# Kernel tuning notes

Measured on AMD Instinct MI355X. Metric: run time of the kernel, lower is better.

## Reference

```python
"""Hybrid streaming-encoder trunk: interleaved differential attention / chunkwise retention layers,
each wrapped in a Conformer-style macaron pair of half-step SwiGLU FFNs, with adaLN conditioning.

Inputs:
  x  (BATCH, SEQ, D_MODEL) float32   residual stream
  c  (BATCH, D_MODEL) float32        per-sequence conditioning vector
  plus per-layer parameters (see setup_inputs).
Output:
  (BATCH, SEQ, D_MODEL) float32

Layer i (pre-RMSNorm, adaLN shift/scale/gate from c, plain residual adds):
  x += 1/2 * g1 * SwiGLU_1(mod(norm(x)))
  x += g2 * Mixer_{i mod 2}(mod(norm(x)))     mixer 0 = differential attention + ALiBi,
                                              mixer 1 = multi-scale retention (chunkwise recurrent)
  x += 1/2 * g3 * SwiGLU_2(mod(norm(x)))
followed by one final RMSNorm. All mixers are chunk-causal with CHUNK = 64.
"""
import math
import jax, jax.numpy as jnp
from jax import lax

D_MODEL = 2048
BATCH = 4
SEQ = 4096
DEPTH = 2

CHUNK = 64
Q_BLOCK = 128
N_MIXERS = 2
N_MOD = 9
D_FF = 5632
EPS = 1e-5

DA_HEADS = 8
DA_HEAD_DIM = D_MODEL // (2 * DA_HEADS)
DA_V_DIM = 2 * DA_HEAD_DIM
DA_QKV_WIDTH = 2 * 2 * DA_HEADS * DA_HEAD_DIM + DA_HEADS * DA_V_DIM

RET_HEADS = 8
RET_QK_DIM = D_MODEL // RET_HEADS
RET_V_DIM = 2 * RET_QK_DIM
RET_V_WIDTH = RET_HEADS * RET_V_DIM
RET_PROJ_WIDTH = 2 * RET_HEADS * RET_QK_DIM + 2 * RET_V_WIDTH

N_DA_LAYERS = (DEPTH + 1) // 2
N_RET_LAYERS = DEPTH // 2


F32 = jnp.float32


def rms_norm(x, g):
    xf = x.astype(F32)
    y = xf * lax.rsqrt(jnp.mean(xf * xf, axis=-1, keepdims=True) + EPS)
    return (y * g.astype(F32)).astype(x.dtype)


def head_layer_norm(o, g):
    of = o.astype(F32)
    mu = jnp.mean(of, axis=-1, keepdims=True)
    d = of - mu
    y = d * lax.rsqrt(jnp.mean(d * d, axis=-1, keepdims=True) + EPS)
    return (y * g.astype(F32)).astype(o.dtype)


def modulate(h, shift, scale):
    return h * (1.0 + scale[:, None, :]) + shift[:, None, :]


def swiglu(h, w_in, w_out):
    a, b = jnp.split(h @ w_in, 2, axis=-1)
    return (jax.nn.silu(a) * b) @ w_out


def alibi_slopes(n_heads):
    return jnp.asarray([2.0 ** (-8.0 * (h + 1) / n_heads) for h in range(n_heads)], dtype=F32)


def diff_attention(h, w_qkv, lam, subln_g, w_o, lambda_init):
    """Differential attention with ALiBi and block-causal chunk mask. h (B,S,D)."""
    B, S, _ = h.shape
    H, d = DA_HEADS, DA_HEAD_DIM
    q, k, v = jnp.split(h @ w_qkv, [2 * H * d, 4 * H * d], axis=-1)
    q = q.reshape(B, S, H, 2, d) * (d ** -0.5)
    k = k.reshape(B, S, H, 2, d)
    v = v.reshape(B, S, H, DA_V_DIM)
    lf = lam.astype(F32)
    lam_val = jnp.exp(jnp.sum(lf[0] * lf[1])) - jnp.exp(jnp.sum(lf[2] * lf[3])) + lambda_init
    slopes = alibi_slopes(H)
    pos = jnp.arange(S)
    key_chunk = pos // CHUNK
    nb = S // Q_BLOCK
    qb = q.reshape(B, nb, Q_BLOCK, H, 2, d).transpose(1, 0, 2, 3, 4, 5)

    def block(args):
        q_blk, b_idx = args
        t = b_idx * Q_BLOCK + jnp.arange(Q_BLOCK)
        s = jnp.einsum("bqhnd,bkhnd->bhnqk", q_blk, k).astype(F32)
        dist = jnp.abs(t[:, None] - pos[None, :]).astype(F32)
        s = s - slopes[:, None, None, None] * dist[None, None]
        allowed = key_chunk[None, :] <= (t // CHUNK)[:, None]
        s = jnp.where(allowed, s, -jnp.inf)
        p = jax.nn.softmax(s, axis=-1)
        a = p[:, :, 0] - lam_val * p[:, :, 1]
        return jnp.einsum("bhqk,bkhe->bqhe", a.astype(v.dtype), v)

    o = lax.map(block, (qb, jnp.arange(nb)))
    o = o.transpose(1, 0, 2, 3, 4).reshape(B, S, H, DA_V_DIM)
    o = rms_norm(o, subln_g) * (1.0 - lambda_init)
    return o.reshape(B, S, H * DA_V_DIM) @ w_o


def retention(h, w_qkvg, gn_g, w_o):
    """Multi-scale retention, chunkwise-recurrent form, chunk-causal. h (B,S,D)."""
    B, S, _ = h.shape
    H, dk, dv, C = RET_HEADS, RET_QK_DIM, RET_V_DIM, CHUNK
    nc = S // C
    q, k, v, g = jnp.split(h @ w_qkvg, [H * dk, 2 * H * dk, 2 * H * dk + H * dv], axis=-1)
    q = q.astype(F32).reshape(B, nc, C, H, dk).transpose(1, 0, 3, 2, 4)
    k = (k.astype(F32) * (dk ** -0.5)).reshape(B, nc, C, H, dk).transpose(1, 0, 3, 2, 4)
    v = v.astype(F32).reshape(B, nc, C, H, dv).transpose(1, 0, 3, 2, 4)
    log_gamma = jnp.log(1.0 - 2.0 ** (-5.0 - jnp.arange(H, dtype=F32)))
    idx = jnp.arange(C, dtype=F32)
    inner_decay = jnp.exp(log_gamma[:, None, None] * jnp.abs(idx[:, None] - idx[None, :]))
    q_decay = jnp.exp(log_gamma[:, None] * idx[None, :])[..., None]
    k_decay = jnp.exp(log_gamma[:, None] * (C - idx)[None, :])[..., None]
    chunk_decay = jnp.exp(log_gamma * C)[:, None, None]

    def step(state, inp):
        qc, kc, vc = inp
        inner = jnp.einsum("bhid,bhjd->bhij", qc, kc) * inner_decay
        o = (jnp.einsum("bhij,bhje->bhie", inner, vc)
             + jnp.einsum("bhid,bhde->bhie", qc * q_decay, state))
        state = state * chunk_decay + jnp.einsum("bhjd,bhje->bhde", kc * k_decay, vc)
        return state, o

    state0 = jnp.zeros((B, H, dk, dv), F32)
    _, o = lax.scan(step, state0, (q, k, v))
    o = o.transpose(1, 0, 3, 2, 4).reshape(B, S, H, dv).astype(h.dtype)
    o = head_layer_norm(o, gn_g).reshape(B, S, H * dv)
    return (jax.nn.silu(g) * o) @ w_o


def setup_inputs(seed: int = 0) -> dict:
    key = jax.random.key(seed)
    ks = jax.random.split(key, 20)
    D, F = D_MODEL, D_FF
    nrm = lambda k, shape, s: jax.random.normal(k, shape, F32) * s
    return {
        "x": nrm(ks[0], (BATCH, SEQ, D), 1.0),
        "c": nrm(ks[1], (BATCH, D), 1.0),
        "ada_w": nrm(ks[2], (DEPTH, D, N_MOD * D), 0.5 * D ** -0.5),
        "ada_b": nrm(ks[3], (DEPTH, N_MOD * D), 0.02),
        "norm_g": 1.0 + nrm(ks[4], (DEPTH, 3, D), 0.02),
        "ffn_w_in": nrm(ks[5], (DEPTH, 2, D, 2 * F), D ** -0.5),
        "ffn_w_out": nrm(ks[6], (DEPTH, 2, F, D), F ** -0.5),
        "da_w_qkv": nrm(ks[7], (N_DA_LAYERS, D, DA_QKV_WIDTH), D ** -0.5),
        "da_lambda": nrm(ks[8], (N_DA_LAYERS, 4, DA_HEAD_DIM), 0.1),
        "da_subln_g": 1.0 + nrm(ks[9], (N_DA_LAYERS, DA_V_DIM), 0.02),
        "da_w_o": nrm(ks[10], (N_DA_LAYERS, DA_HEADS * DA_V_DIM, D), (DA_HEADS * DA_V_DIM) ** -0.5),
        "ret_w_qkvg": nrm(ks[11], (N_RET_LAYERS, D, RET_PROJ_WIDTH), D ** -0.5),
        "ret_gn_g": 1.0 + nrm(ks[12], (N_RET_LAYERS, RET_V_DIM), 0.02),
        "ret_w_o": nrm(ks[13], (N_RET_LAYERS, RET_V_WIDTH, D), RET_V_WIDTH ** -0.5),
        "final_g": 1.0 + nrm(ks[14], (D,), 0.02),
    }


def reference(x, c, ada_w, ada_b, norm_g, ffn_w_in, ffn_w_out, da_w_qkv, da_lambda, da_subln_g,
              da_w_o, ret_w_qkvg, ret_gn_g, ret_w_o, final_g):
    cs = jax.nn.silu(c)
    for i in range(DEPTH):
        mod = cs @ ada_w[i] + ada_b[i]
        sh1, sc1, g1, sh2, sc2, g2, sh3, sc3, g3 = jnp.split(mod, N_MOD, axis=-1)
        h = modulate(rms_norm(x, norm_g[i, 0]), sh1, sc1)
        x = x + 0.5 * g1[:, None, :] * swiglu(h, ffn_w_in[i, 0], ffn_w_out[i, 0])
        h = modulate(rms_norm(x, norm_g[i, 1]), sh2, sc2)
        j = i // N_MIXERS
        if i % N_MIXERS == 0:
            lambda_init = 0.8 - 0.6 * math.exp(-0.3 * i)
            y = diff_attention(h, da_w_qkv[j], da_lambda[j], da_subln_g[j], da_w_o[j], lambda_init)
        else:
            y = retention(h, ret_w_qkvg[j], ret_gn_g[j], ret_w_o[j])
        x = x + g2[:, None, :] * y
        h = modulate(rms_norm(x, norm_g[i, 2]), sh3, sc3)
        x = x + 0.5 * g3[:, None, :] * swiglu(h, ffn_w_in[i, 1], ffn_w_out[i, 1])
    return rms_norm(x, final_g)
```

## Files before the change

### kernel.hip

```cpp
#include <hip/hip_runtime.h>
#include <cstdio>
#include <cstdint>
#include <cmath>
namespace pg8 {
#define PG8_LAS __attribute__((address_space(3)))
typedef unsigned short bf16_t;
typedef short bf16x8 __attribute__((ext_vector_type(8)));
typedef float f32x4 __attribute__((ext_vector_type(4)));
typedef unsigned u32x4 __attribute__((ext_vector_type(4)));
constexpr int XS_PANEL = 32 * 16384 + 2048;
constexpr int BM = 256, BK = 64, HALF = 128, HTB = HALF * BK * 2  , STAGE_BYTES = 8 * HTB, NXCD = 8, WGM = 4;

__host__ __device__ __forceinline__ int lds_byte(int r, int c) { const int st = (r >> 4) * 2 + (c >> 5), rr = r & 15, cc = c & 31, ob = rr * 64 + cc * 2; return st * 1024 + (ob ^ (((ob >> 9) & 1) << 5)); }
__host__ __device__ __forceinline__ void stage_rc(int b, int& R, int& C) { const int st = b / 1024, sb = b % 1024, swz = sb ^ (((sb >> 9) & 1) << 5); R = (st >> 1) * 16 + swz / 64; C = (st & 1) * 32 + (swz % 64) / 2; }
__host__ __device__ __forceinline__ int perm32(int rho) { const int n = rho >> 4, i = rho & 15; return 8 * (i >> 2) + 4 * n + (i & 3); }

struct Unit { int pm, pn; };
struct Gemm { const bf16_t* A; const bf16_t* Bt; int M, N, K, lda, ldb, atiled; };

struct StaticOrder {
    int nM, nN, nwg, G, c;
    __host__ __device__ void init(int M, int N, int G_, int c_) { nM = M / BM; nN = N / BM; nwg = nM * nN; G = G_; c = c_; }
    __host__ __device__ bool next(int i, Unit& u) const {
        const long L = (long)i * G + c; if (L >= nwg) return false;
// ... 494 lines not shown
    for (int s = 0; s < 6; ++s) {
        const int layer = s / 3, j = s % 3;
        const bf16* Wt; int N;
        if (s == 1) { Wt = (const bf16*)(A_ws + WS_WQKV); N = NQKV; } else if (s == 4) { Wt = (const bf16*)(A_ws + WS_WQKVG); N = NPROJ; }
        else { const int f = (s == 0) ? 0 : (s == 2) ? 1 : (s == 3) ? 2 : 3; Wt = (const bf16*)(A_ws + WS_WIN + (size_t)f * WIN_BYTES); N = FF2; }
        float sh[4][32];
#pragma unroll
        for (int b = 0; b < 4; ++b)
#pragma unroll
            for (int jj = 0; jj < 4; ++jj) { const float* sp = A_mod + (size_t)(layer * NB + b) * NMOD + (3 * j) * DM + 8 * F.lane + 512 * jj;
                const f32x4 a = *(const f32x4*)sp, c = *(const f32x4*)(sp + 4);
                sh[b][8 * jj + 0] = a.x; sh[b][8 * jj + 1] = a.y; sh[b][8 * jj + 2] = a.z; sh[b][8 * jj + 3] = a.w; sh[b][8 * jj + 4] = c.x; sh[b][8 * jj + 5] = c.y; sh[b][8 * jj + 6] = c.z; sh[b][8 * jj + 7] = c.w; }
        for (int n = gw; n < N; n += NGW) {
            const bf16* wr = Wt + wt_off(n, 8 * (F.lane & 7), DM) + (size_t)(F.lane >> 3) * 16384;
            float a0 = 0.f, a1 = 0.f, a2 = 0.f, a3 = 0.f;
#pragma unroll
            for (int jj = 0; jj < 4; ++jj) { const v4u wv = *(const v4u*)(wr + (size_t)(8 * jj) * 16384);
                const float w0 = bflo(wv.x), w1 = bfhi(wv.x), w2 = bflo(wv.y), w3 = bfhi(wv.y), w4 = bflo(wv.z), w5 = bfhi(wv.z), w6 = bflo(wv.w), w7 = bfhi(wv.w);
#define PRE_DOT(acc, b) acc += w0 * sh[b][8 * jj] + w1 * sh[b][8 * jj + 1] + w2 * sh[b][8 * jj + 2] + w3 * sh[b][8 * jj + 3] + w4 * sh[b][8 * jj + 4] + w5 * sh[b][8 * jj + 5] + w6 * sh[b][8 * jj + 6] + w7 * sh[b][8 * jj + 7]
                PRE_DOT(a0, 0); PRE_DOT(a1, 1); PRE_DOT(a2, 2); PRE_DOT(a3, 3);
#undef PRE_DOT
            }
            a0 = wave_sum(a0); a1 = wave_sum(a1); a2 = wave_sum(a2); a3 = wave_sum(a3);
            if (F.lane == 0) { float* bo = bias + (size_t)(s * NB) * BIASP + n; bo[0] = a0; bo[BIASP] = a1; bo[2 * BIASP] = a2; bo[3 * BIASP] = a3; }
        }
    }
}
__device__ __forceinline__ void ssq_reduce(Frame& F, const float* part, float* ssq) {
    for (int row = blockIdx.x * (NWAVES * 64) + F.tid; row < M; row += F.G * NWAVES * 64) { float s = 0.f;
#pragma unroll
        for (int k = 0; k < 32; ++k) s += part[(size_t)k * M + row];
        ssq[row] = s; }
}
__device__ __forceinline__ void final_phase(Frame& F, const unsigned short* xh, float* out, const float* g) {
    const int gw = blockIdx.x * NWAVES + F.wave, NGW = F.G * NWAVES;
    for (int m = gw; m < M; m += NGW) {
        const unsigned short* xr = xh + (size_t)(m >> 8) * 8 * 65536 + (size_t)(m & 255) * 256 + 4 * F.lane;
        f32x4 v[8]; float ss = 0.f;
#pragma unroll
        for (int j = 0; j < 8; ++j) { const v2u h = *(const v2u*)(xr + (size_t)j * 65536); const pg8::f32x2 a = pg8::unpk_f16(h.x), c = pg8::unpk_f16(h.y);
            v[j] = (f32x4){a.x, a.y, c.x, c.y}; ss += (v[j].x * v[j].x + v[j].y * v[j].y) + (v[j].z * v[j].z + v[j].w * v[j].w); }
        const float rstd = 1.0f / sqrtf(wave_sum(ss) * (1.0f / DM) + EPS);
        f32x4* orow = (f32x4*)(out + (size_t)m * DM); const f32x4* g4 = (const f32x4*)g;
#pragma unroll
        for (int j = 0; j < 8; ++j) orow[F.lane + 64 * j] = (v[j] * rstd) * g4[F.lane + 64 * j];
    }
}

constexpr size_t WS_KMAX = 65536;
__device__ __forceinline__ void att_kmax_phase(Frame& F, const bf16* qkv, unsigned* kmax) {
    const int gw = blockIdx.x * NWAVES + F.wave, NGW = F.G * NWAVES;
    for (int r8 = gw; r8 < M / 8; r8 += NGW) {
        float mx = 0.f;
        for (int j = 0; j < 8; ++j) { const v4u* kp = (const v4u*)(qkv + (size_t)(8 + (F.lane >> 3)) * PJT + (size_t)(r8 * 8 + j) * 256 + 32 * (F.lane & 7)); float ss = 0.f;
#pragma unroll
            for (int u = 0; u < 4; ++u) { const v4u kk = kp[u];
                ss += bflo(kk.x) * bflo(kk.x) + bfhi(kk.x) * bfhi(kk.x) + bflo(kk.y) * bflo(kk.y) + bfhi(kk.y) * bfhi(kk.y) + bflo(kk.z) * bflo(kk.z) + bfhi(kk.z) * bfhi(kk.z) + bflo(kk.w) * bflo(kk.w) + bfhi(kk.w) * bfhi(kk.w); }
            ss += __shfl_xor(ss, 1); ss += __shfl_xor(ss, 2); mx = fmaxf(mx, ss); }
        if ((F.lane & 3) == 0) atomicMax(kmax + ((r8 * 8) >> 12) * 16 + (F.lane >> 2), __float_as_uint(mx));
    }
}
namespace attp {
typedef short bf16x8 __attribute__((ext_vector_type(8)));
typedef short s16x4 __attribute__((ext_vector_type(4)));
typedef float f32x16 __attribute__((ext_vector_type(16)));
constexpr int KTILE = 2 * 32 * 256;
// ... 162 lines not shown
                const float rs = 1.0f / sqrtf(ssq * (1.0f / 256.0f) + EPS);
                const unsigned ovoff = (unsigned)((32 * rg + (lane2 & 31)) * LDH + 4 * hh2) * 2u; const int osoff = ((rowbase + c * 64) * LDH + h * 256) * 2;
                const LAS float* sg = (const LAS float*)(L + SUBG_OFF) + 4 * hh2;
#pragma unroll
                for (int eb = 0; eb < 8; ++eb)
#pragma unroll
                    for (int g = 0; g < 4; ++g) { const f32x4 gg = *(const LAS f32x4*)(sg + 32 * eb + 8 * g);
                        v2u wv; wv.x = pk2(o[eb][4 * g + 0] * rs * gg.x, o[eb][4 * g + 1] * rs * gg.y); wv.y = pk2(o[eb][4 * g + 2] * rs * gg.z, o[eb][4 * g + 3] * rs * gg.w);
                        __builtin_amdgcn_raw_buffer_store_b64(wv, rs_ao, ovoff, osoff + (32 * eb + 8 * g) * 2, 0); }
            }
            __syncthreads();
        }
    }
}

namespace ret {
typedef short bf16x8 __attribute__((ext_vector_type(8)));
typedef short s16x4 __attribute__((ext_vector_type(4)));
typedef float f32x16 __attribute__((ext_vector_type(16)));
constexpr int TS = 1040, TILE = 32 * TS, VS = 1088, VTILE = 8 * VS, PS = 272, PTILE = 32 * PS, SG = 264, SPLANE = 64 * SG, STILE = 2 * SPLANE;
constexpr int QB_OFF = 0, KB_OFF = TILE, VB_OFF = 3 * TILE, ST_OFF = VB_OFF + 2 * VTILE, P_OFF = ST_OFF + STILE, END_OFF = P_OFF + PTILE;
static_assert(END_OFF <= MISC_OFF && ST_OFF % 16 == 0 && P_OFF % 16 == 0, "retention LDS map");
__device__ __forceinline__ s16x4 vtr(const LAS char* p) { return __builtin_bit_cast(s16x4, __builtin_amdgcn_ds_read_tr16_b64_v4i16((LAS s16x4*)p)); }
}
#define RET_BAR0() asm volatile("s_waitcnt vmcnt(0) lgkmcnt(0)\n\ts_barrier" ::: "memory")
#define RET_BAR1() asm volatile("s_waitcnt lgkmcnt(0)\n\ts_barrier" ::: "memory")
__device__ __forceinline__ void ret_phase(Frame& F, const bf16* proj, bf16* ro) {
    using namespace ret;
    __builtin_amdgcn_s_waitcnt(0x0F70);
    LAS char* L = (LAS char*)F.lds;
    const int lane = F.lane, r = lane & 31, hh = lane >> 5, w = F.wave;
    const int q4 = (lane & 15) >> 2, p4 = lane & 3, blk = (lane >> 4) & 1;
    const v4u sd_proj = make_srd(proj, (unsigned)(48 * PJT * 2));
    const v4u sd_ro = make_srd(ro, (unsigned)(16 * PJT * 2));
    const unsigned lo_qk = (unsigned)((lane >> 5) * 32 * 512 + (lane & 31) * 16);
    const unsigned lo_v = (unsigned)((lane >> 3) * 8 * 512 + (lane & 7) * 16);
    const int jb = w & 1, ib = (w >> 1) & 1, eb = w & 1;
    const int rb = r * TS + hh * 16;
    const int ktr_l = (8 * hh + q4) * TS + 32 * blk + 8 * p4 + 64 * w;
    const int vtr_l = q4 * VS + hh * 128 + 32 * blk + 8 * p4;
    const int str_l = ST_OFF + 2 * hh * SG + q4 * 64 + 32 * blk + 8 * p4;
    const int stw_l = ST_OFF + (8 * w + (r >> 2)) * SG + (r & 3) * 64 + 8 * hh;
    const int pw_l = P_OFF + r * PS + 8 * hh, pr_l = P_OFF + r * PS + 16 * hh;
    const int vsc_l = w * VS + lane * 16;
    for (int it = blockIdx.x; it < NB * 8 * 8; it += F.G) {
        const int sl = (it >> 3) & 7, bh_ = ((it & 7) << 2) | (it >> 6), h = bh_ & 7, b = bh_ >> 3;
        const int rowbase = b * SEQ;
        const float lg2 = log2f(1.0f - exp2f(-5.0f - (float)h));
        const float g64 = exp2f(lg2 * 64.0f);
        float Dk[16];
#pragma unroll
        for (int i = 0; i < 16; ++i) { const int jj = 32 * jb + (i & 3) + 8 * (i >> 2) + 4 * hh, dj = (32 * ib + r) - jj; Dk[i] = exp2f(lg2 * (float)((dj < 0 ? -dj : dj) + jj - 64)); }
        const float qdec = exp2f(lg2 * (float)(32 * ib + r));
        const float vdec = exp2f(lg2 * (float)(64 - (w + 8 * (lane >> 3))));
        f32x16 acc[2];
#pragma unroll
        for (int e2 = 0; e2 < 2; ++e2)
#pragma unroll
            for (int i = 0; i < 16; ++i) acc[e2][i] = 0.f;
        const int qtile_b = (int)(((size_t)h * PJT + (size_t)rowbase * 256) * 2), ktile_b = (int)(((size_t)(8 + h) * PJT + (size_t)rowbase * 256) * 2),
                  vtile_b = (int)(((size_t)(16 + 2 * h + (sl >> 2)) * PJT + (size_t)rowbase * 256 + (sl & 3) * 64) * 2);
        const unsigned ovoff = (unsigned)((32 * ib + r) * 256 + 4 * hh) * 2u;
#define RET_ISSUE_QK(tile_b, n, bufoff) do { _Pragma("unroll") for (int i_ = 0; i_ < 4; ++i_) { const int pc_ = 4 * w + i_; \
        dma16(sd_proj, lo_qk, (tile_b) + ((n) * 64 + pc_) * 512, (LAS void*)(L + (bufoff) + pc_ * TS)); } } while (0)
#define RET_ISSUE_V(n, bufoff) dma16(sd_proj, lo_v, vtile_b + ((n) * 64 + w) * 512, (LAS void*)(L + (bufoff) + w * VS))
#define RET_ST_WRITE() do { _Pragma("unroll") for (int e2_ = 0; e2_ < 2; ++e2_) _Pragma("unroll") for (int g_ = 0; g_ < 4; ++g_) { v2u sv_; \
            sv_.x = pk2(acc[e2_][4 * g_ + 0], acc[e2_][4 * g_ + 1]); sv_.y = pk2(acc[e2_][4 * g_ + 2], acc[e2_][4 * g_ + 3]); *(LAS v2u*)(L + stw_l + e2_ * SPLANE + 16 * g_) = sv_; } } while (0)
        RET_BAR0();
        RET_ISSUE_QK(qtile_b, 0, QB_OFF); RET_ISSUE_QK(ktile_b, 0, KB_OFF); RET_ISSUE_V(0, VB_OFF);
        v4u qr[4];
#define RET_QLOAD(n) do { const int n_ = (n) < 64 ? (n) : 63; _Pragma("unroll") for (int i_ = 0; i_ < 4; ++i_) qr[i_] = bload16(sd_proj, lo_qk, qtile_b + (n_ * 64 + 4 * w + i_) * 512); } while (0)
        RET_QLOAD(1);
        RET_ST_WRITE();
        for (int n = 0; n < 64; ++n) {
            if (w >= 4 && n > 0) asm volatile("s_waitcnt vmcnt(8) lgkmcnt(0)\n\ts_barrier" ::: "memory"); else asm volatile("s_waitcnt vmcnt(4) lgkmcnt(0)\n\ts_barrier" ::: "memory");
            const int kb_off = KB_OFF + (n & 1) * TILE, vb_off = VB_OFF + (n & 1) * VTILE;
            const int n1 = n + 1 < 64 ? n + 1 : 63;
#define RET_ISSUE_PIECE(j) do { if ((j) < 4) dma16(sd_proj, lo_qk, ktile_b + (n1 * 64 + 4 * w + (j)) * 512, (LAS void*)(L + KB_OFF + ((n + 1) & 1) * TILE + (4 * w + (j)) * TS)); \
                                else RET_ISSUE_V(n1, VB_OFF + ((n + 1) & 1) * VTILE); } while (0)
            {
                LAS v4u* vp = (LAS v4u*)(L + vb_off + vsc_l);
                const v4u vv = *vp;
                acc[0] = acc[0] * g64; acc[1] = acc[1] * g64;
                v4u vo; vo.x = pk2(bflo(vv.x) * vdec, bfhi(vv.x) * vdec); vo.y = pk2(bflo(vv.y) * vdec, bfhi(vv.y) * vdec); vo.z = pk2(bflo(vv.z) * vdec, bfhi(vv.z) * vdec); vo.w = pk2(bflo(vv.w) * vdec, bfhi(vv.w) * vdec);
                *vp = vo;
            }
            f32x16 t;
#pragma unroll
            for (int j = 0; j < 5; ++j) RET_ISSUE_PIECE(j);
            if (w < 4) {
                const unsigned ap_ = (unsigned)(uintptr_t)(L + kb_off + rb + jb * 512), bp_ = (unsigned)(uintptr_t)(L + QB_OFF + rb + ib * 512);
                asm volatile("s_nop 4\n\tds_read_b128 v[200:203], %[a] offset:0\n\tds_read_b128 v[204:207], %[b] offset:0\n\tds_read_b128 v[208:211], %[a] offset:32\n\tds_read_b128 v[212:215], %[b] offset:32\n\tds_read_b128 v[216:219], %[a] offset:64\n\tds_read_b128 v[220:223], %[b] offset:64\n\tds_read_b128 v[224:227], %[a] offset:96\n\tds_read_b128 v[228:231], %[b] offset:96\n\tds_read_b128 v[232:235], %[a] offset:128\n\tds_read_b128 v[236:239], %[b] offset:128\n\ts_waitcnt lgkmcnt(8)\n\tv_mfma_f32_32x32x16_bf16 %[t], v[200:203], v[204:207], 0\n\tds_read_b128 v[200:203], %[a] offset:160\n\tds_read_b128 v[204:207], %[b] offset:160\n\ts_waitcnt lgkmcnt(8)\n\tv_mfma_f32_32x32x16_bf16 %[t], v[208:211], v[212:215], %[t]\n\tds_read_b128 v[208:211], %[a] offset:192\n\tds_read_b128 v[212:215], %[b] offset:192\n\ts_waitcnt lgkmcnt(8)\n\tv_mfma_f32_32x32x16_bf16 %[t], v[216:219], v[220:223], %[t]\n\tds_read_b128 v[216:219], %[a] offset:224\n\tds_read_b128 v[220:223], %[b] offset:224\n\ts_waitcnt lgkmcnt(8)\n\tv_mfma_f32_32x32x16_bf16 %[t], v[224:227], v[228:231], %[t]\n\tds_read_b128 v[224:227], %[a] offset:256\n\tds_read_b128 v[228:231], %[b] offset:256\n\ts_waitcnt lgkmcnt(8)\n\tv_mfma_f32_32x32x16_bf16 %[t], v[232:235], v[236:239], %[t]\n\tds_read_b128 v[232:235], %[a] offset:288\n\tds_read_b128 v[236:239], %[b] offset:288\n\ts_waitcnt lgkmcnt(8)\n\tv_mfma_f32_32x32x16_bf16 %[t], v[200:203], v[204:207], %[t]\n\tds_read_b128 v[200:203], %[a] offset:320\n\tds_read_b128 v[204:207], %[b] offset:320\n\ts_waitcnt lgkmcnt(8)\n\tv_mfma_f32_32x32x16_bf16 %[t], v[208:211], v[212:215], %[t]\n\tds_read_b128 v[208:211], %[a] offset:352\n\tds_read_b128 v[212:215], %[b] offset:352\n\ts_waitcnt lgkmcnt(8)\n\tv_mfma_f32_32x32x16_bf16 %[t], v[216:219], v[220:223], %[t]\n\tds_read_b128 v[216:219], %[a] offset:384\n\tds_read_b128 v[220:223], %[b] offset:384\n\ts_waitcnt lgkmcnt(8)\n\tv_mfma_f32_32x32x16_bf16 %[t], v[224:227], v[228:231], %[t]\n\tds_read_b128 v[224:227], %[a] offset:416\n\tds_read_b128 v[228:231], %[b] offset:416\n\ts_waitcnt lgkmcnt(8)\n\tv_mfma_f32_32x32x16_bf16 %[t], v[232:235], v[236:239], %[t]\n\tds_read_b128 v[232:235], %[a] offset:448\n\tds_read_b128 v[236:239], %[b] offset:448\n\ts_waitcnt lgkmcnt(8)\n\tv_mfma_f32_32x32x16_bf16 %[t], v[200:203], v[204:207], %[t]\n\tds_read_b128 v[200:203], %[a] offset:480\n\tds_read_b128 v[204:207], %[b] offset:480\n\ts_waitcnt lgkmcnt(8)\n\tv_mfma_f32_32x32x16_bf16 %[t], v[208:211], v[212:215], %[t]\n\ts_waitcnt lgkmcnt(6)\n\tv_mfma_f32_32x32x16_bf16 %[t], v[216:219], v[220:223], %[t]\n\ts_waitcnt lgkmcnt(4)\n\tv_mfma_f32_32x32x16_bf16 %[t], v[224:227], v[228:231], %[t]\n\ts_waitcnt lgkmcnt(2)\n\tv_mfma_f32_32x32x16_bf16 %[t], v[232:235], v[236:239], %[t]\n\ts_waitcnt lgkmcnt(0)\n\tv_mfma_f32_32x32x16_bf16 %[t], v[200:203], v[204:207], %[t]\n\ts_nop 15" : [t] "=&v"(t) : [a] "v"(ap_), [b] "v"(bp_) : "memory", "v200", "v201", "v202", "v203", "v204", "v205", "v206", "v207", "v208", "v209", "v210", "v211", "v212", "v213", "v214", "v215", "v216", "v217", "v218", "v219", "v220", "v221", "v222", "v223", "v224", "v225", "v226", "v227", "v228", "v229", "v230", "v231", "v232", "v233", "v234", "v235", "v236", "v237", "v238", "v239");
#pragma unroll
                for (int g = 0; g < 4; ++g) { v2u wv; wv.x = pk2(t[4 * g + 0] * Dk[4 * g + 0], t[4 * g + 1] * Dk[4 * g + 1]); wv.y = pk2(t[4 * g + 2] * Dk[4 * g + 2], t[4 * g + 3] * Dk[4 * g + 3]);
                    *(LAS v2u*)(L + pw_l + ib * 128 + jb * 64 + 16 * g) = wv; }
            } else {
                const unsigned ap_ = (unsigned)(uintptr_t)(L + str_l + eb * SPLANE), bp_ = (unsigned)(uintptr_t)(L + QB_OFF + rb + ib * 512);
                asm volatile("s_nop 4\n\tds_read_b64_tr_b16 v[200:201], %[a] offset:0\n\tds_read_b64_tr_b16 v[202:203], %[a] offset:264\n\tds_read_b128 v[204:207], %[b] offset:0\n\tds_read_b64_tr_b16 v[208:209], %[a] offset:1056\n\tds_read_b64_tr_b16 v[210:211], %[a] offset:1320\n\tds_read_b128 v[212:215], %[b] offset:32\n\tds_read_b64_tr_b16 v[216:217], %[a] offset:2112\n\tds_read_b64_tr_b16 v[218:219], %[a] offset:2376\n\tds_read_b128 v[220:223], %[b] offset:64\n\tds_read_b64_tr_b16 v[224:225], %[a] offset:3168\n\tds_read_b64_tr_b16 v[226:227], %[a] offset:3432\n\tds_read_b128 v[228:231], %[b] offset:96\n\tds_read_b64_tr_b16 v[232:233], %[a] offset:4224\n\tds_read_b64_tr_b16 v[234:235], %[a] offset:4488\n\tds_read_b128 v[236:239], %[b] offset:128\n\ts_waitcnt lgkmcnt(12)\n\tv_mfma_f32_32x32x16_bf16 %[t], v[200:203], v[204:207], 0\n\tds_read_b64_tr_b16 v[200:201], %[a] offset:5280\n\tds_read_b64_tr_b16 v[202:203], %[a] offset:5544\n\tds_read_b128 v[204:207], %[b] offset:160\n\ts_waitcnt lgkmcnt(12)\n\tv_mfma_f32_32x32x16_bf16 %[t], v[208:211], v[212:215], %[t]\n\tds_read_b64_tr_b16 v[208:209], %[a] offset:6336\n\tds_read_b64_tr_b16 v[210:211], %[a] offset:6600\n\tds_read_b128 v[212:215], %[b] offset:192\n\ts_waitcnt lgkmcnt(12)\n\tv_mfma_f32_32x32x16_bf16 %[t], v[216:219], v[220:223], %[t]\n\tds_read_b64_tr_b16 v[216:217], %[a] offset:7392\n\tds_read_b64_tr_b16 v[218:219], %[a] offset:7656\n\tds_read_b128 v[220:223], %[b] offset:224\n\ts_waitcnt lgkmcnt(12)\n\tv_mfma_f32_32x32x16_bf16 %[t], v[224:227], v[228:231], %[t]\n\tds_read_b64_tr_b16 v[224:225], %[a] offset:8448\n\tds_read_b64_tr_b16 v[226:227], %[a] offset:8712\n\tds_read_b128 v[228:231], %[b] offset:256\n\ts_waitcnt lgkmcnt(12)\n\tv_mfma_f32_32x32x16_bf16 %[t], v[232:235], v[236:239], %[t]\n\tds_read_b64_tr_b16 v[232:233], %[a] offset:9504\n\tds_read_b64_tr_b16 v[234:235], %[a] offset:9768\n\tds_read_b128 v[236:239], %[b] offset:288\n\ts_waitcnt lgkmcnt(12)\n\tv_mfma_f32_32x32x16_bf16 %[t], v[200:203], v[204:207], %[t]\n\tds_read_b64_tr_b16 v[200:201], %[a] offset:10560\n\tds_read_b64_tr_b16 v[202:203], %[a] offset:10824\n\tds_read_b128 v[204:207], %[b] offset:320\n\ts_waitcnt lgkmcnt(12)\n\tv_mfma_f32_32x32x16_bf16 %[t], v[208:211], v[212:215], %[t]\n\tds_read_b64_tr_b16 v[208:209], %[a] offset:11616\n\tds_read_b64_tr_b16 v[210:211], %[a] offset:11880\n\tds_read_b128 v[212:215], %[b] offset:352\n\ts_waitcnt lgkmcnt(12)\n\tv_mfma_f32_32x32x16_bf16 %[t], v[216:219], v[220:223], %[t]\n\tds_read_b64_tr_b16 v[216:217], %[a] offset:12672\n\tds_read_b64_tr_b16 v[218:219], %[a] offset:12936\n\tds_read_b128 v[220:223], %[b] offset:384\n\ts_waitcnt lgkmcnt(12)\n\tv_mfma_f32_32x32x16_bf16 %[t], v[224:227], v[228:231], %[t]\n\tds_read_b64_tr_b16 v[224:225], %[a] offset:13728\n\tds_read_b64_tr_b16 v[226:227], %[a] offset:13992\n\tds_read_b128 v[228:231], %[b] offset:416\n\ts_waitcnt lgkmcnt(12)\n\tv_mfma_f32_32x32x16_bf16 %[t], v[232:235], v[236:239], %[t]\n\tds_read_b64_tr_b16 v[232:233], %[a] offset:14784\n\tds_read_b64_tr_b16 v[234:235], %[a] offset:15048\n\tds_read_b128 v[236:239], %[b] offset:448\n\ts_waitcnt lgkmcnt(12)\n\tv_mfma_f32_32x32x16_bf16 %[t], v[200:203], v[204:207], %[t]\n\tds_read_b64_tr_b16 v[200:201], %[a] offset:15840\n\tds_read_b64_tr_b16 v[202:203], %[a] offset:16104\n\tds_read_b128 v[204:207], %[b] offset:480\n\ts_waitcnt lgkmcnt(12)\n\tv_mfma_f32_32x32x16_bf16 %[t], v[208:211], v[212:215], %[t]\n\ts_waitcnt lgkmcnt(9)\n\tv_mfma_f32_32x32x16_bf16 %[t], v[216:219], v[220:223], %[t]\n\ts_waitcnt lgkmcnt(6)\n\tv_mfma_f32_32x32x16_bf16 %[t], v[224:227], v[228:231], %[t]\n\ts_waitcnt lgkmcnt(3)\n\tv_mfma_f32_32x32x16_bf16 %[t], v[232:235], v[236:239], %[t]\n\ts_waitcnt lgkmcnt(0)\n\tv_mfma_f32_32x32x16_bf16 %[t], v[200:203], v[204:207], %[t]\n\ts_nop 15" : [t] "=&v"(t) : [a] "v"(ap_), [b] "v"(bp_) : "memory", "v200", "v201", "v202", "v203", "v204", "v205", "v206", "v207", "v208", "v209", "v210", "v211", "v212", "v213", "v214", "v215", "v216", "v217", "v218", "v219", "v220", "v221", "v222", "v223", "v224", "v225", "v226", "v227", "v228", "v229", "v230", "v231", "v232", "v233", "v234", "v235", "v236", "v237", "v238", "v239");
                t = t * qdec;
            }
            RET_BAR1();
            asm volatile("s_waitcnt vmcnt(5)" : "+v"(qr[0]), "+v"(qr[1]), "+v"(qr[2]), "+v"(qr[3]) :: "memory");
#pragma unroll
            for (int i = 0; i < 4; ++i) *(LAS v4u*)(L + QB_OFF + (4 * w + i) * TS + lane * 16) = qr[i];
            const int n2 = n + 2 < 64 ? n + 2 : 63;
            if (w >= 4) {
                { const unsigned va_ = (unsigned)(uintptr_t)(L + vb_off + vtr_l + eb * 64), pa_ = (unsigned)(uintptr_t)(L + pr_l + ib * 128);
                  asm volatile("s_nop 4\n\tds_read_b64_tr_b16 v[200:201], %[v] offset:0\n\tds_read_b64_tr_b16 v[202:203], %[v] offset:4352\n\tds_read_b128 v[204:207], %[p] offset:0\n\tds_read_b64_tr_b16 v[208:209], %[v] offset:256\n\tds_read_b64_tr_b16 v[210:211], %[v] offset:4608\n\tds_read_b128 v[212:215], %[p] offset:32\n\tds_read_b64_tr_b16 v[216:217], %[v] offset:512\n\tds_read_b64_tr_b16 v[218:219], %[v] offset:4864\n\tds_read_b128 v[220:223], %[p] offset:64\n\tds_read_b64_tr_b16 v[224:225], %[v] offset:768\n\tds_read_b64_tr_b16 v[226:227], %[v] offset:5120\n\tds_read_b128 v[228:231], %[p] offset:96\n\ts_waitcnt lgkmcnt(9)\n\tv_mfma_f32_32x32x16_bf16 %[t], v[200:203], v[204:207], %[t]\n\ts_waitcnt lgkmcnt(6)\n\tv_mfma_f32_32x32x16_bf16 %[t], v[208:211], v[212:215], %[t]\n\ts_waitcnt lgkmcnt(3)\n\tv_mfma_f32_32x32x16_bf16 %[t], v[216:219], v[220:223], %[t]\n\ts_waitcnt lgkmcnt(0)\n\tv_mfma_f32_32x32x16_bf16 %[t], v[224:227], v[228:231], %[t]\n\ts_nop 15" : [t] "+v"(t) : [v] "v"(va_), [p] "v"(pa_) : "memory", "v200", "v201", "v202", "v203", "v204", "v205", "v206", "v207", "v208", "v209", "v210", "v211", "v212", "v213", "v214", "v215", "v216", "v217", "v218", "v219", "v220", "v221", "v222", "v223", "v224", "v225", "v226", "v227", "v228", "v229", "v230", "v231"); }
                const int osoff = (int)(((size_t)(2 * h + (sl >> 2)) * PJT + (size_t)(rowbase + 64 * n) * 256 + (sl & 3) * 64 + 32 * eb) * 2);
#pragma unroll
                for (int g = 0; g < 4; ++g) { v2u wv; wv.x = pk2(t[4 * g + 0], t[4 * g + 1]); wv.y = pk2(t[4 * g + 2], t[4 * g + 3]);
                    bstore8(sd_ro, wv, ovoff, osoff + 16 * g); }
            }
#pragma unroll
            for (int ks = 0; ks < 4; ++ks) qr[ks] = bload16(sd_proj, lo_qk, qtile_b + (n2 * 64 + 4 * w + ks) * 512);
            { const unsigned ka_ = (unsigned)(uintptr_t)(L + kb_off + ktr_l), va_ = (unsigned)(uintptr_t)(L + vb_off + vtr_l);
              asm volatile("s_nop 4\n\tds_read_b64_tr_b16 v[200:201], %[k] offset:0\n\tds_read_b64_tr_b16 v[202:203], %[k] offset:4160\n\tds_read_b64_tr_b16 v[204:205], %[v] offset:0\n\tds_read_b64_tr_b16 v[206:207], %[v] offset:4352\n\tds_read_b64_tr_b16 v[208:209], %[v] offset:64\n\tds_read_b64_tr_b16 v[210:211], %[v] offset:4416\n\tds_read_b64_tr_b16 v[212:213], %[k] offset:16640\n\tds_read_b64_tr_b16 v[214:215], %[k] offset:20800\n\tds_read_b64_tr_b16 v[216:217], %[v] offset:256\n\tds_read_b64_tr_b16 v[218:219], %[v] offset:4608\n\tds_read_b64_tr_b16 v[220:221], %[v] offset:320\n\tds_read_b64_tr_b16 v[222:223], %[v] offset:4672\n\ts_waitcnt lgkmcnt(6)\n\tv_mfma_f32_32x32x16_bf16 %[c0], v[204:207], v[200:203], %[c0]\n\tv_mfma_f32_32x32x16_bf16 %[c1], v[208:211], v[200:203], %[c1]\n\tds_read_b64_tr_b16 v[224:225], %[k] offset:512\n\tds_read_b64_tr_b16 v[226:227], %[k] offset:4672\n\tds_read_b64_tr_b16 v[228:229], %[v] offset:512\n\tds_read_b64_tr_b16 v[230:231], %[v] offset:4864\n\tds_read_b64_tr_b16 v[232:233], %[v] offset:576\n\tds_read_b64_tr_b16 v[234:235], %[v] offset:4928\n\ts_waitcnt lgkmcnt(6)\n\tv_mfma_f32_32x32x16_bf16 %[c0], v[216:219], v[212:215], %[c0]\n\tv_mfma_f32_32x32x16_bf16 %[c1], v[220:223], v[212:215], %[c1]\n\tds_read_b64_tr_b16 v[200:201], %[k] offset:17152\n\tds_read_b64_tr_b16 v[202:203], %[k] offset:21312\n\tds_read_b64_tr_b16 v[204:205], %[v] offset:768\n\tds_read_b64_tr_b16 v[206:207], %[v] offset:5120\n\tds_read_b64_tr_b16 v[208:209], %[v] offset:832\n\tds_read_b64_tr_b16 v[210:211], %[v] offset:5184\n\ts_waitcnt lgkmcnt(6)\n\tv_mfma_f32_32x32x16_bf16 %[c0], v[228:231], v[224:227], %[c0]\n\tv_mfma_f32_32x32x16_bf16 %[c1], v[232:235], v[224:227], %[c1]\n\ts_waitcnt lgkmcnt(0)\n\tv_mfma_f32_32x32x16_bf16 %[c0], v[204:207], v[200:203], %[c0]\n\tv_mfma_f32_32x32x16_bf16 %[c1], v[208:211], v[200:203], %[c1]\n\ts_nop 15" : [c0] "+v"(acc[0]), [c1] "+v"(acc[1]) : [k] "v"(ka_), [v] "v"(va_) : "memory", "v200", "v201", "v202", "v203", "v204", "v205", "v206", "v207", "v208", "v209", "v210", "v211", "v212", "v213", "v214", "v215", "v216", "v217", "v218", "v219", "v220", "v221", "v222", "v223", "v224", "v225", "v226", "v227", "v228", "v229", "v230", "v231", "v232", "v233", "v234", "v235"); }
            RET_ST_WRITE();
        }
#undef RET_ST_WRITE
#undef RET_ISSUE_V
#undef RET_ISSUE_QK
#undef RET_QLOAD
#undef RET_ISSUE_PIECE
    }
    RET_BAR0();
}

__device__ __forceinline__ void retfin_phase(Frame& F, const bf16* ro, const bf16* proj, const float* gn, bf16* rg) {
    const int gw = blockIdx.x * NWAVES + F.wave, NGW = F.G * NWAVES;
    const f32x4 g0 = *(const f32x4*)(gn + F.lane * 8), g1 = *(const f32x4*)(gn + F.lane * 8 + 4);
    for (int m = gw; m < M; m += NGW) {
        v4u ov[8], gv[8];
#pragma unroll
        for (int h = 0; h < 8; ++h) { ov[h] = *(const v4u*)(ro + (size_t)(2 * h + (F.lane >> 5)) * PJT + (size_t)m * 256 + (F.lane & 31) * 8); gv[h] = *(const v4u*)(proj + (size_t)(32 + 2 * h + (F.lane >> 5)) * PJT + (size_t)m * 256 + (F.lane & 31) * 8); }
#pragma unroll
        for (int h = 0; h < 8; ++h) {
            float x[8] = {bflo(ov[h].x), bfhi(ov[h].x), bflo(ov[h].y), bfhi(ov[h].y), bflo(ov[h].z), bfhi(ov[h].z), bflo(ov[h].w), bfhi(ov[h].w)};
            const float gt[8] = {bflo(gv[h].x), bfhi(gv[h].x), bflo(gv[h].y), bfhi(gv[h].y), bflo(gv[h].z), bfhi(gv[h].z), bflo(gv[h].w), bfhi(gv[h].w)};
            float s = 0.f;
#pragma unroll
            for (int k = 0; k < 8; ++k) s += x[k];
            const float mu = wave_sum(s) * (1.0f / 512.0f); float q = 0.f;
#pragma unroll
            for (int k = 0; k < 8; ++k) { x[k] -= mu; q += x[k] * x[k]; }
            const float rstd = 1.0f / sqrtf(wave_sum(q) * (1.0f / 512.0f) + EPS);
            v4u w; w.x = pk2(x[0] * rstd * g0.x * gt[0], x[1] * rstd * g0.y * gt[1]); w.y = pk2(x[2] * rstd * g0.z * gt[2], x[3] * rstd * g0.w * gt[3]);
            w.z = pk2(x[4] * rstd * g1.x * gt[4], x[5] * rstd * g1.y * gt[5]); w.w = pk2(x[6] * rstd * g1.z * gt[6], x[7] * rstd * g1.w * gt[7]);
            *(v4u*)(rg + (size_t)m * LDR + h * 512 + F.lane * 8) = w;
        }
    }
}

constexpr int NPH = 18;
struct Args { const float* in[15]; float* out; unsigned char* ws; int ph_lo, ph_hi; };
static_assert(sizeof(Args) == 17 * 8 + 8, "Args has no padding");
__global__ void __launch_bounds__(NWAVES * 64, 2) mk_fwd(Args args) {
    extern __shared__ __attribute__((aligned(16))) unsigned char lds[];
    Frame F;
    F.lds = (LAS unsigned char*)lds;
    F.MISC = (volatile LAS unsigned*)(F.lds + MISC_OFF);
    F.tid = threadIdx.x; F.lane = F.tid & 63; F.wave = __builtin_amdgcn_readfirstlane(F.tid >> 6);
    F.G = gridDim.x;
    unsigned char* ws = args.ws;
    F.ctl = (gu32*)(ws + WS_CTL);
    if (F.tid < 64) F.MISC[F.tid] = 0u;
    __syncthreads();
    XcdBarrier bar; bar.bar = (unsigned*)(F.ctl + CW_BAR); bar.x = 0; bar.st = nullptr;
    if (MK_ONE_LAUNCH) bar = xcd_barrier_post((unsigned*)(F.ctl + CW_BAR), F.MISC + 8);
    const int lo = args.ph_lo, hi = args.ph_hi;
#define IN(k) (lo <= (k) && (k) < hi)
#define SEAM(k) do { if (IN(k) && IN((k) + 1)) xcd_barrier(bar); } while (0)
    const float* x_in = args.in[0]; const float* c_in = args.in[1]; const float* ada_w = args.in[2]; const float* ada_b = args.in[3]; const float* norm_g = args.in[4];
    const float* da_lambda = args.in[8]; const float* da_subln = args.in[9]; const float* ret_gn = args.in[12]; const float* final_g = args.in[14];
    float* xres = args.out;
    unsigned short* XH = (unsigned short*)(ws + WS_XH);
    float* mod = (float*)(ws + WS_MOD);
    bf16* Hb = (bf16*)(ws + WS_H); bf16* BIG = (bf16*)(ws + WS_BIG); bf16* AO = (bf16*)(ws + WS_AO); bf16* RO = (bf16*)(ws + WS_RO);
    LAS unsigned char* glds = F.lds + RING_OFF;

    if (IN(0)) {
        mod_phase(F, c_in, ada_w, ada_b, mod);
        WPtrs P{args.in[5], args.in[6], args.in[7], args.in[10], args.in[11], args.in[13], ws};
        convert_phase(F, P);
    }
    SEAM(0);
    if (IN(1)) pre_phase(F, x_in, norm_g, mod, ws);
    SEAM(1);
    float* gsm = (float*)(ws + WS_GSM); float* biasv = (float*)(ws + WS_BIAS); float* ssq = (float*)(ws + WS_SSQ);
    float* PART = (float*)(ws + WS_AO - 2 * MiB);
#define GATE_OF(s) (mod + (size_t)((s) / 3) * NB * NMOD + (3 * ((s) % 3) + 2) * DM)
#define FFN_BLOCK(PH, f, s, XIN, NEXT, SN, FIRST) \
    if (IN(PH)) { if ((s) != 0) { ssq_reduce(F, PART, ssq + (size_t)(s) * M); xcd_barrier(bar); } pg8::Gemm g{Hb, (const bf16*)(ws + WS_WIN + (f) * WIN_BYTES), M, FF2, DM, LDH, LDH, 1}; pg8::StaticOrder S; S.init(M, FF2, F.G, (int)blockIdx.x); \
        pg8::EpiSwiglu E{BIG, LDF, ssq + (size_t)(s) * M, biasv + (size_t)(s) * NB * BIASP, BIASP}; pg8::gemm_phase<pg8::EpiSwiglu, pg8::StaticOrder, PG8_ALIGN, PG8_SP2>(glds, g, S, E); } \
    SEAM(PH); \
    if (IN((PH) + 1)) { pg8::Gemm g{BIG, (const bf16*)(ws + WS_WOUT + (f) * WOUT_BYTES), M, DM, FF, LDF, LDF, 1}; pg8::StaticOrder S; S.init(M, DM, F.G, (int)blockIdx.x); \
        pg8::EpiResid<NEXT, FIRST> E{(XIN), XH, GATE_OF(s), Hb, gsm + (size_t)(SN) * NB * DM, PART, NMOD, LDH, 0.5f, 0}; \
        pg8::gemm_phase<pg8::EpiResid<NEXT, FIRST>, pg8::StaticOrder, PG8_ALIGN, PG8_SP2>(glds, g, S, E); } \
    SEAM((PH) + 1);

    FFN_BLOCK(2, 0, 0, x_in, true, 1, true)
    if (IN(4)) { ssq_reduce(F, PART, ssq + (size_t)1 * M); xcd_barrier(bar); pg8::Gemm g{Hb, (const bf16*)(ws + WS_WQKV), M, NQKV, DM, LDH, LDH, 1}; pg8::StaticOrder S; S.init(M, NQKV, F.G, (int)blockIdx.x);
        pg8::EpiProj<0> E{BIG, LDQ, QSCALE, ssq + (size_t)1 * M, biasv + (size_t)1 * NB * BIASP, BIASP}; pg8::gemm_phase<pg8::EpiProj<0>, pg8::StaticOrder, PG8_ALIGN, PG8_SP2>(glds, g, S, E); }
    SEAM(4);
    if (IN(5)) { att_kmax_phase(F, BIG, (unsigned*)(ws + WS_KMAX)); xcd_barrier(bar); att_pc_phase(F, BIG, AO, da_lambda, da_subln, (const float*)(ws + WS_KMAX)); }
    SEAM(5);
    if (IN(6)) { pg8::Gemm g{AO, (const bf16*)(ws + WS_WODA), M, DM, DM, LDH, LDH, 0}; pg8::StaticOrder S; S.init(M, DM, F.G, (int)blockIdx.x);
        pg8::EpiResid<true, false> E{XH, XH, GATE_OF(1), Hb, gsm + (size_t)2 * NB * DM, PART, NMOD, LDH, 1.0f, 0};
        pg8::gemm_phase<pg8::EpiResid<true, false>, pg8::StaticOrder, PG8_ALIGN, PG8_SP2>(glds, g, S, E); }
    SEAM(6);
    FFN_BLOCK(7, 1, 2, XH, true, 3, false)
    FFN_BLOCK(9, 2, 3, XH, true, 4, false)
    if (IN(11)) { ssq_reduce(F, PART, ssq + (size_t)4 * M); xcd_barrier(bar); pg8::Gemm g{Hb, (const bf16*)(ws + WS_WQKVG), M, NPROJ, DM, LDH, LDH, 1}; pg8::StaticOrder S; S.init(M, NPROJ, F.G, (int)blockIdx.x);
        pg8::EpiProj<1> E{BIG, LDP, 1.0f, ssq + (size_t)4 * M, biasv + (size_t)4 * NB * BIASP, BIASP}; pg8::gemm_phase<pg8::EpiProj<1>, pg8::StaticOrder, PG8_ALIGN, PG8_SP2>(glds, g, S, E); }
    SEAM(11);
    if (IN(12)) ret_phase(F, BIG, RO);
    SEAM(12);
    if (IN(13)) retfin_phase(F, RO, BIG, ret_gn, AO);
    SEAM(13);
    if (IN(14)) { pg8::Gemm g{AO, (const bf16*)(ws + WS_WORET), M, DM, RVW, LDR, LDR, 0}; pg8::StaticOrder S; S.init(M, DM, F.G, (int)blockIdx.x);
        pg8::EpiResid<true, false> E{XH, XH, GATE_OF(4), Hb, gsm + (size_t)5 * NB * DM, PART, NMOD, LDH, 1.0f, 0};
        pg8::gemm_phase<pg8::EpiResid<true, false>, pg8::StaticOrder, PG8_ALIGN, PG8_SP2>(glds, g, S, E); }
    SEAM(14);
    FFN_BLOCK(15, 3, 5, XH, false, 0, false)
    if (IN(17)) final_phase(F, XH, xres, final_g);
#undef IN
#undef SEAM
#undef GATE_OF
#undef FFN_BLOCK
}

extern "C" void kernel_launch(void* const* d_in, const int* in_sizes, int n_in, void* d_out, int out_size, void* d_ws, size_t ws_size, hipStream_t stream) {
    static int grid = 0;
    if (grid == 0) {
        if (n_in != 15 || in_sizes[0] != M * DM || out_size != M * DM || ws_size < WS_END) { fprintf(stderr, "kernel_launch: unexpected shapes: n_in %d in0 %d out %d ws %zu (need %zu)\n", n_in, n_in > 0 ? in_sizes[0] : -1, out_size, ws_size, (size_t)WS_END); grid = -1; return; }
        int dev = 0, cus = 0, per_cu = 0;
        if (hipGetDevice(&dev) != hipSuccess || hipDeviceGetAttribute(&cus, hipDeviceAttributeMultiprocessorCount, dev) != hipSuccess) { fprintf(stderr, "kernel_launch: device query failed\n"); grid = -1; return; }
        if (hipFuncSetAttribute((const void*)mk_fwd, hipFuncAttributeMaxDynamicSharedMemorySize, LDS_BYTES) != hipSuccess) { fprintf(stderr, "kernel_launch: hipFuncSetAttribute failed\n"); grid = -1; return; }
        if (hipOccupancyMaxActiveBlocksPerMultiprocessor(&per_cu, (const void*)mk_fwd, NWAVES * 64, LDS_BYTES) != hipSuccess || per_cu < 1) fprintf(stderr, "kernel_launch: note: occupancy query reports %d workgroups per CU\n", per_cu);
        (void)hipGetLastError();
        grid = cus;
    }
    if (grid < 0) return;
    if (hipMemsetAsync((char*)d_ws + WS_CTL, 0, CTL_ZERO_BYTES, stream) != hipSuccess) { fprintf(stderr, "kernel_launch: memset failed\n"); return; }
    Args a{};
    for (int i = 0; i < 15; ++i) a.in[i] = (const float*)d_in[i];
// ... 11 lines not shown
```

Measured before the change: 6.400 ms.

## Replace global ssq reduction barrier with per-block local reduction; relayout retention output

Result: no change. 6.373 ms (-0.4%).

```diff
diff --git a/kernel.hip b/kernel.hip
--- a/kernel.hip
+++ b/kernel.hip
@@ -550,6 +550,23 @@
         for (int k = 0; k < 32; ++k) s += part[(size_t)k * M + row];
         ssq[row] = s; }
 }
+__device__ __forceinline__ void ssq_pair(Frame& F, const float* part, float* ssq, int pa, int pb) {
+    const int pm = (F.tid < 256) ? pa : pb;
+    if (pm >= 0) { const int row = pm * 256 + (F.tid & 255); float s = 0.f;
+#pragma unroll
+        for (int k = 0; k < 32; ++k) s += part[(size_t)k * M + row];
+        ssq[row] = s; }
+}
+template <class Sched> __device__ __forceinline__ void ssq_local(Frame& F, const Sched& S, const float* part, float* ssq) {
+    int p0 = -1, p1 = -1; pg8::Unit u;
+    for (int i = 0; S.next(i, u); ++i) {
+        if (u.pm == p0 || u.pm == p1) continue;
+        if (p0 < 0) p0 = u.pm; else if (p1 < 0) p1 = u.pm; else { ssq_pair(F, part, ssq, p0, p1); p0 = u.pm; p1 = -1; }
+    }
+    ssq_pair(F, part, ssq, p0, p1);
+    asm volatile("s_waitcnt vmcnt(0)" ::: "memory");
+    __syncthreads();
+}
 __device__ __forceinline__ void final_phase(Frame& F, const unsigned short* xh, float* out, const float* g) {
     const int gw = blockIdx.x * NWAVES + F.wave, NGW = F.G * NWAVES;
     for (int m = gw; m < M; m += NGW) {
@@ -778,7 +795,7 @@
     const int lane = F.lane, r = lane & 31, hh = lane >> 5, w = F.wave;
     const int q4 = (lane & 15) >> 2, p4 = lane & 3, blk = (lane >> 4) & 1;
     const v4u sd_proj = make_srd(proj, (unsigned)(48 * PJT * 2));
-    const v4u sd_ro = make_srd(ro, (unsigned)(16 * PJT * 2));
+    const v4u sd_ro = make_srd(ro, (unsigned)(M * LDR * 2));
     const unsigned lo_qk = (unsigned)((lane >> 5) * 32 * 512 + (lane & 31) * 16);
     const unsigned lo_v = (unsigned)((lane >> 3) * 8 * 512 + (lane & 7) * 16);
     const int jb = w & 1, ib = (w >> 1) & 1, eb = w & 1;
@@ -806,7 +823,7 @@
             for (int i = 0; i < 16; ++i) acc[e2][i] = 0.f;
         const int qtile_b = (int)(((size_t)h * PJT + (size_t)rowbase * 256) * 2), ktile_b = (int)(((size_t)(8 + h) * PJT + (size_t)rowbase * 256) * 2),
                   vtile_b = (int)(((size_t)(16 + 2 * h + (sl >> 2)) * PJT + (size_t)rowbase * 256 + (sl & 3) * 64) * 2);
-        const unsigned ovoff = (unsigned)((32 * ib + r) * 256 + 4 * hh) * 2u;
+        const unsigned ovoff = (unsigned)((32 * ib + r) * LDR + 4 * hh) * 2u;
 #define RET_ISSUE_QK(tile_b, n, bufoff) do { _Pragma("unroll") for (int i_ = 0; i_ < 4; ++i_) { const int pc_ = 4 * w + i_; \
         dma16(sd_proj, lo_qk, (tile_b) + ((n) * 64 + pc_) * 512, (LAS void*)(L + (bufoff) + pc_ * TS)); } } while (0)
 #define RET_ISSUE_V(n, bufoff) dma16(sd_proj, lo_v, vtile_b + ((n) * 64 + w) * 512, (LAS void*)(L + (bufoff) + w * VS))
@@ -853,7 +870,7 @@
             if (w >= 4) {
                 { const unsigned va_ = (unsigned)(uintptr_t)(L + vb_off + vtr_l + eb * 64), pa_ = (unsigned)(uintptr_t)(L + pr_l + ib * 128);
                   asm volatile("s_nop 4\n\tds_read_b64_tr_b16 v[200:201], %[v] offset:0\n\tds_read_b64_tr_b16 v[202:203], %[v] offset:4352\n\tds_read_b128 v[204:207], %[p] offset:0\n\tds_read_b64_tr_b16 v[208:209], %[v] offset:256\n\tds_read_b64_tr_b16 v[210:211], %[v] offset:4608\n\tds_read_b128 v[212:215], %[p] offset:32\n\tds_read_b64_tr_b16 v[216:217], %[v] offset:512\n\tds_read_b64_tr_b16 v[218:219], %[v] offset:4864\n\tds_read_b128 v[220:223], %[p] offset:64\n\tds_read_b64_tr_b16 v[224:225], %[v] offset:768\n\tds_read_b64_tr_b16 v[226:227], %[v] offset:5120\n\tds_read_b128 v[228:231], %[p] offset:96\n\ts_waitcnt lgkmcnt(9)\n\tv_mfma_f32_32x32x16_bf16 %[t], v[200:203], v[204:207], %[t]\n\ts_waitcnt lgkmcnt(6)\n\tv_mfma_f32_32x32x16_bf16 %[t], v[208:211], v[212:215], %[t]\n\ts_waitcnt lgkmcnt(3)\n\tv_mfma_f32_32x32x16_bf16 %[t], v[216:219], v[220:223], %[t]\n\ts_waitcnt lgkmcnt(0)\n\tv_mfma_f32_32x32x16_bf16 %[t], v[224:227], v[228:231], %[t]\n\ts_nop 15" : [t] "+v"(t) : [v] "v"(va_), [p] "v"(pa_) : "memory", "v200", "v201", "v202", "v203", "v204", "v205", "v206", "v207", "v208", "v209", "v210", "v211", "v212", "v213", "v214", "v215", "v216", "v217", "v218", "v219", "v220", "v221", "v222", "v223", "v224", "v225", "v226", "v227", "v228", "v229", "v230", "v231"); }
-                const int osoff = (int)(((size_t)(2 * h + (sl >> 2)) * PJT + (size_t)(rowbase + 64 * n) * 256 + (sl & 3) * 64 + 32 * eb) * 2);
+                const int osoff = ((rowbase + 64 * n) * LDR + h * 512 + sl * 64 + 32 * eb) * 2;
 #pragma unroll
                 for (int g = 0; g < 4; ++g) { v2u wv; wv.x = pk2(t[4 * g + 0], t[4 * g + 1]); wv.y = pk2(t[4 * g + 2], t[4 * g + 3]);
                     bstore8(sd_ro, wv, ovoff, osoff + 16 * g); }
@@ -879,7 +896,7 @@
     for (int m = gw; m < M; m += NGW) {
         v4u ov[8], gv[8];
 #pragma unroll
-        for (int h = 0; h < 8; ++h) { ov[h] = *(const v4u*)(ro + (size_t)(2 * h + (F.lane >> 5)) * PJT + (size_t)m * 256 + (F.lane & 31) * 8); gv[h] = *(const v4u*)(proj + (size_t)(32 + 2 * h + (F.lane >> 5)) * PJT + (size_t)m * 256 + (F.lane & 31) * 8); }
+        for (int h = 0; h < 8; ++h) { ov[h] = *(const v4u*)(ro + (size_t)m * LDR + h * 512 + F.lane * 8); gv[h] = *(const v4u*)(proj + (size_t)(32 + 2 * h + (F.lane >> 5)) * PJT + (size_t)m * 256 + (F.lane & 31) * 8); }
 #pragma unroll
         for (int h = 0; h < 8; ++h) {
             float x[8] = {bflo(ov[h].x), bfhi(ov[h].x), bflo(ov[h].y), bfhi(ov[h].y), bflo(ov[h].z), bfhi(ov[h].z), bflo(ov[h].w), bfhi(ov[h].w)};
@@ -937,7 +954,7 @@
     float* PART = (float*)(ws + WS_AO - 2 * MiB);
 #define GATE_OF(s) (mod + (size_t)((s) / 3) * NB * NMOD + (3 * ((s) % 3) + 2) * DM)
 #define FFN_BLOCK(PH, f, s, XIN, NEXT, SN, FIRST) \
-    if (IN(PH)) { if ((s) != 0) { ssq_reduce(F, PART, ssq + (size_t)(s) * M); xcd_barrier(bar); } pg8::Gemm g{Hb, (const bf16*)(ws + WS_WIN + (f) * WIN_BYTES), M, FF2, DM, LDH, LDH, 1}; pg8::StaticOrder S; S.init(M, FF2, F.G, (int)blockIdx.x); \
+    if (IN(PH)) { pg8::Gemm g{Hb, (const bf16*)(ws + WS_WIN + (f) * WIN_BYTES), M, FF2, DM, LDH, LDH, 1}; pg8::StaticOrder S; S.init(M, FF2, F.G, (int)blockIdx.x); if ((s) != 0) ssq_local(F, S, PART, ssq + (size_t)(s) * M); \
         pg8::EpiSwiglu E{BIG, LDF, ssq + (size_t)(s) * M, biasv + (size_t)(s) * NB * BIASP, BIASP}; pg8::gemm_phase<pg8::EpiSwiglu, pg8::StaticOrder, PG8_ALIGN, PG8_SP2>(glds, g, S, E); } \
     SEAM(PH); \
     if (IN((PH) + 1)) { pg8::Gemm g{BIG, (const bf16*)(ws + WS_WOUT + (f) * WOUT_BYTES), M, DM, FF, LDF, LDF, 1}; pg8::StaticOrder S; S.init(M, DM, F.G, (int)blockIdx.x); \
@@ -946,7 +963,7 @@
     SEAM((PH) + 1);
 
     FFN_BLOCK(2, 0, 0, x_in, true, 1, true)
-    if (IN(4)) { ssq_reduce(F, PART, ssq + (size_t)1 * M); xcd_barrier(bar); pg8::Gemm g{Hb, (const bf16*)(ws + WS_WQKV), M, NQKV, DM, LDH, LDH, 1}; pg8::StaticOrder S; S.init(M, NQKV, F.G, (int)blockIdx.x);
+    if (IN(4)) { pg8::Gemm g{Hb, (const bf16*)(ws + WS_WQKV), M, NQKV, DM, LDH, LDH, 1}; pg8::StaticOrder S; S.init(M, NQKV, F.G, (int)blockIdx.x); ssq_local(F, S, PART, ssq + (size_t)1 * M);
         pg8::EpiProj<0> E{BIG, LDQ, QSCALE, ssq + (size_t)1 * M, biasv + (size_t)1 * NB * BIASP, BIASP}; pg8::gemm_phase<pg8::EpiProj<0>, pg8::StaticOrder, PG8_ALIGN, PG8_SP2>(glds, g, S, E); }
     SEAM(4);
     if (IN(5)) { att_kmax_phase(F, BIG, (unsigned*)(ws + WS_KMAX)); xcd_barrier(bar); att_pc_phase(F, BIG, AO, da_lambda, da_subln, (const float*)(ws + WS_KMAX)); }
@@ -957,7 +974,7 @@
     SEAM(6);
     FFN_BLOCK(7, 1, 2, XH, true, 3, false)
     FFN_BLOCK(9, 2, 3, XH, true, 4, false)
-    if (IN(11)) { ssq_reduce(F, PART, ssq + (size_t)4 * M); xcd_barrier(bar); pg8::Gemm g{Hb, (const bf16*)(ws + WS_WQKVG), M, NPROJ, DM, LDH, LDH, 1}; pg8::StaticOrder S; S.init(M, NPROJ, F.G, (int)blockIdx.x);
+    if (IN(11)) { pg8::Gemm g{Hb, (const bf16*)(ws + WS_WQKVG), M, NPROJ, DM, LDH, LDH, 1}; pg8::StaticOrder S; S.init(M, NPROJ, F.G, (int)blockIdx.x); ssq_local(F, S, PART, ssq + (size_t)4 * M);
         pg8::EpiProj<1> E{BIG, LDP, 1.0f, ssq + (size_t)4 * M, biasv + (size_t)4 * NB * BIASP, BIASP}; pg8::gemm_phase<pg8::EpiProj<1>, pg8::StaticOrder, PG8_ALIGN, PG8_SP2>(glds, g, S, E); }
     SEAM(11);
     if (IN(12)) ret_phase(F, BIG, RO);
```
